# Kernel tuning notes

Measured on AMD Instinct MI355X. Metric: run time of the kernel, lower is better.

The kernel has to match this reference:

```python
"""Two-layer hybrid causal decoder trunk.

Layer 0 (even): RMSNorm -> one combined input projection whose columns are split
  between (A) a causal multi-scale pooling mixer (4 channel groups, trailing windows
  2/4/8/16, mean minus token, per-group linear map, per-channel scale) and (B) causal
  differential attention (4 heads, two softmax maps per head, learned lambda, partial
  rotary on the first quarter of each q/k head dim, per-head RMS sub-norm); the two
  head-group outputs are concatenated and mixed by one output projection; residual add.
Layer 1 (odd): RMSNorm -> (C) Conformer convolution module (pointwise+GLU, causal
  depthwise conv width 31, LayerNorm over channels, swish, pointwise); residual add.
Every layer: RMSNorm -> squared-ReLU MLP (hidden 4*D_MODEL); residual add.
Final RMSNorm.

Input  x: (BATCH, SEQ, D_MODEL) float32
Output  : (BATCH, SEQ, D_MODEL)
"""
import math
import jax, jax.numpy as jnp
from jax import lax

D_MODEL = 1024
BATCH = 4
SEQ = 8192
DEPTH = 2

N_EVEN = (DEPTH + 1) // 2
N_ODD = DEPTH // 2

POOL_WIDTH = D_MODEL // 2
POOL_WINDOWS = (2, 4, 8, 16)
N_POOL_GROUPS = len(POOL_WINDOWS)
POOL_GROUP = POOL_WIDTH // N_POOL_GROUPS

ATTN_WIDTH = D_MODEL - POOL_WIDTH
DA_HEAD_V = 128
DA_HEADS = ATTN_WIDTH // DA_HEAD_V
DA_HEAD_QK = DA_HEAD_V // 2
ROT_DIM = DA_HEAD_QK // 4
ROPE_THETA = 500000.0
Q_BLOCK = 128

IN_WIDTH = POOL_WIDTH + 3 * ATTN_WIDTH

CONV_WIDTH = D_MODEL
CONV_KERNEL = 31

D_FF = 4 * D_MODEL

RMS_EPS = 1e-6
LN_EPS = 1e-5
SUBLN_EPS = 1e-5


def rmsnorm(x, g, eps=RMS_EPS):
    xf = x.astype(jnp.float32)
    y = xf * lax.rsqrt(jnp.mean(xf * xf, axis=-1, keepdims=True) + eps)
    return (y * g.astype(jnp.float32)).astype(x.dtype)


def layernorm(x, g, b, eps=LN_EPS):
    xf = x.astype(jnp.float32)
    mu = jnp.mean(xf, axis=-1, keepdims=True)
    var = jnp.mean(jnp.square(xf - mu), axis=-1, keepdims=True)
    y = (xf - mu) * lax.rsqrt(var + eps)
    return (y * g.astype(jnp.float32) + b.astype(jnp.float32)).astype(x.dtype)


def rope_tables(S):
    pos = jnp.arange(S, dtype=jnp.float32)
    inv_freq = ROPE_THETA ** (-jnp.arange(0, ROT_DIM, 2, dtype=jnp.float32) / ROT_DIM)
    ang = pos[:, None] * inv_freq[None, :]
    return jnp.cos(ang), jnp.sin(ang)


def rope_partial(x, cos, sin):
    half = ROT_DIM // 2
    xr = x[..., :ROT_DIM].astype(jnp.float32)
    x1, x2 = xr[..., :half], xr[..., half:]
    c = cos[None, :, None, None, :]
    s = sin[None, :, None, None, :]
    rot = jnp.concatenate([x1 * c - x2 * s, x2 * c + x1 * s], axis=-1).astype(x.dtype)
    return jnp.concatenate([rot, x[..., ROT_DIM:]], axis=-1)


def multiscale_pool(u):
    B, S, _ = u.shape
    uf = u.astype(jnp.float32).reshape(B, S, N_POOL_GROUPS, POOL_GROUP)
    cs = jnp.cumsum(uf, axis=1)
    t = jnp.arange(S)
    outs = []
    for g, w in enumerate(POOL_WINDOWS):
        c = cs[:, :, g]
        prev = jnp.pad(c, ((0, 0), (w, 0), (0, 0)))[:, :S]
        cnt = jnp.minimum(t + 1, w).astype(jnp.float32)[None, :, None]
        outs.append((c - prev) / cnt - uf[:, :, g])
    return jnp.stack(outs, axis=2).astype(u.dtype)


def diff_attention(q, k, v, lam):
    B, S = q.shape[:2]
    nb = S // Q_BLOCK
    scale = DA_HEAD_QK ** -0.5
    qb = q.reshape(B, nb, Q_BLOCK, DA_HEADS, 2, DA_HEAD_QK).transpose(1, 0, 2, 3, 4, 5)
    k_pos = jnp.arange(S)

    def one_block(args):
        i, qi = args
        s = jnp.einsum('bqhcd,bkhcd->bhcqk', qi, k,
                       preferred_element_type=jnp.float32) * scale
        q_pos = i * Q_BLOCK + jnp.arange(Q_BLOCK)
        mask = k_pos[None, :] <= q_pos[:, None]
        s = jnp.where(mask, s, -jnp.inf)
        p = jax.nn.softmax(s, axis=-1)
        w = p[:, :, 0] - lam * p[:, :, 1]
        return jnp.einsum('bhqk,bkhe->bqhe', w.astype(v.dtype), v)

    out = lax.map(one_block, (jnp.arange(nb), qb))
    return out.transpose(1, 0, 2, 3, 4).reshape(B, S, DA_HEADS, DA_HEAD_V)


def pool_diff_mixer(h, layer_idx, cos, sin, w_in, pool_w, pool_scale,
                    lam_q1, lam_k1, lam_q2, lam_k2, subln, w_out):
    B, S, _ = h.shape
    z = h @ w_in
    u = z[..., :POOL_WIDTH]
    q = z[..., POOL_WIDTH:POOL_WIDTH + ATTN_WIDTH].reshape(B, S, DA_HEADS, 2, DA_HEAD_QK)
    k = z[..., POOL_WIDTH + ATTN_WIDTH:POOL_WIDTH + 2 * ATTN_WIDTH].reshape(
        B, S, DA_HEADS, 2, DA_HEAD_QK)
    v = z[..., POOL_WIDTH + 2 * ATTN_WIDTH:].reshape(B, S, DA_HEADS, DA_HEAD_V)

    pooled = multiscale_pool(u)
    a_out = jnp.einsum('bsgc,gcd->bsgd', pooled, pool_w).reshape(B, S, POOL_WIDTH)
    a_out = a_out * pool_scale

    q = rope_partial(q, cos, sin)
    k = rope_partial(k, cos, sin)
    lambda_init = 0.8 - 0.6 * math.exp(-0.3 * layer_idx)
    lam = (jnp.exp(jnp.sum(lam_q1.astype(jnp.float32) * lam_k1.astype(jnp.float32)))
           - jnp.exp(jnp.sum(lam_q2.astype(jnp.float32) * lam_k2.astype(jnp.float32)))
           + lambda_init)
    o = diff_attention(q, k, v, lam)
    o = rmsnorm(o, subln, SUBLN_EPS) * (1.0 - lambda_init)
    b_out = o.reshape(B, S, ATTN_WIDTH)

    return jnp.concatenate([a_out, b_out.astype(a_out.dtype)], axis=-1) @ w_out


def conformer_conv(h, pw1_w, pw1_b, dw_w, dw_b, ln_g, ln_b, pw2_w, pw2_b):
    a = h @ pw1_w + pw1_b
    g = a[..., :CONV_WIDTH] * jax.nn.sigmoid(a[..., CONV_WIDTH:])
    y = lax.conv_general_dilated(
        g, dw_w[:, None, :].astype(g.dtype), window_strides=(1,),
        padding=((CONV_KERNEL - 1, 0),),
        dimension_numbers=('NWC', 'WIO', 'NWC'),
        feature_group_count=CONV_WIDTH) + dw_b
    y = jax.nn.silu(layernorm(y, ln_g, ln_b))
    return y @ pw2_w + pw2_b


def sq_relu_mlp(h, w_up, w_down):
    return jnp.square(jax.nn.relu(h @ w_up)) @ w_down


def setup_inputs(seed: int = 0) -> dict:
    key = jax.random.key(seed)
    ks = iter(jax.random.split(key, 32))

    def nrm(shape, scale):
        return jax.random.normal(next(ks), shape, jnp.float32) * scale

    def gain(shape):
        return 1.0 + nrm(shape, 0.05)

    return {
        "x": nrm((BATCH, SEQ, D_MODEL), 1.0),
        "mix_norm": gain((DEPTH, D_MODEL)),
        "mlp_norm": gain((DEPTH, D_MODEL)),
        "w_up": nrm((DEPTH, D_MODEL, D_FF), D_MODEL ** -0.5),
        "w_down": nrm((DEPTH, D_FF, D_MODEL), D_FF ** -0.5),
        "final_norm": gain((D_MODEL,)),
        "w_in": nrm((N_EVEN, D_MODEL, IN_WIDTH), D_MODEL ** -0.5),
        "pool_w": nrm((N_EVEN, N_POOL_GROUPS, POOL_GROUP, POOL_GROUP), POOL_GROUP ** -0.5),
        "pool_scale": gain((N_EVEN, POOL_WIDTH)),
        "lam_q1": nrm((N_EVEN, DA_HEAD_QK), 0.1),
        "lam_k1": nrm((N_EVEN, DA_HEAD_QK), 0.1),
        "lam_q2": nrm((N_EVEN, DA_HEAD_QK), 0.1),
        "lam_k2": nrm((N_EVEN, DA_HEAD_QK), 0.1),
        "subln": gain((N_EVEN, DA_HEAD_V)),
        "w_out": nrm((N_EVEN, D_MODEL, D_MODEL), D_MODEL ** -0.5),
        "conv_pw1_w": nrm((N_ODD, D_MODEL, 2 * CONV_WIDTH), D_MODEL ** -0.5),
        "conv_pw1_b": nrm((N_ODD, 2 * CONV_WIDTH), 0.02),
        "conv_dw_w": nrm((N_ODD, CONV_KERNEL, CONV_WIDTH), CONV_KERNEL ** -0.5),
        "conv_dw_b": nrm((N_ODD, CONV_WIDTH), 0.02),
        "conv_ln_g": gain((N_ODD, CONV_WIDTH)),
        "conv_ln_b": nrm((N_ODD, CONV_WIDTH), 0.02),
        "conv_pw2_w": nrm((N_ODD, CONV_WIDTH, D_MODEL), CONV_WIDTH ** -0.5),
        "conv_pw2_b": nrm((N_ODD, D_MODEL), 0.02),
    }


def reference(x, mix_norm, mlp_norm, w_up, w_down, final_norm,
              w_in, pool_w, pool_scale, lam_q1, lam_k1, lam_q2, lam_k2, subln, w_out,
              conv_pw1_w, conv_pw1_b, conv_dw_w, conv_dw_b, conv_ln_g, conv_ln_b,
              conv_pw2_w, conv_pw2_b):
    S = x.shape[1]
    cos, sin = rope_tables(S)
    h = x
    for l in range(DEPTH):
        j = l // 2
        hn = rmsnorm(h, mix_norm[l])
        if l % 2 == 0:
            mix = pool_diff_mixer(hn, l, cos, sin, w_in[j], pool_w[j], pool_scale[j],
                                  lam_q1[j], lam_k1[j], lam_q2[j], lam_k2[j],
                                  subln[j], w_out[j])
        else:
            mix = conformer_conv(hn, conv_pw1_w[j], conv_pw1_b[j], conv_dw_w[j],
                                 conv_dw_b[j], conv_ln_g[j], conv_ln_b[j],
                                 conv_pw2_w[j], conv_pw2_b[j])
        h = h + mix.astype(h.dtype)
        h = h + sq_relu_mlp(rmsnorm(h, mlp_norm[l]), w_up[l], w_down[l]).astype(h.dtype)
    return rmsnorm(h, final_norm)
```

## Files before the change

### kernel.hip

```cpp
#include <hip/hip_runtime.h>
#include <hip/hip_cooperative_groups.h>
#include <cstdio>
#include <cstdint>
#include <cmath>
namespace cg = cooperative_groups;

__device__ __forceinline__ int opaque_tid() { int t = threadIdx.x; asm volatile("" : "+v"(t)); return t; }

namespace pg8 {
#define PG8_LAS __attribute__((address_space(3)))
typedef unsigned short bf16_t;
typedef short bf16x8 __attribute__((ext_vector_type(8)));
typedef float f32x4 __attribute__((ext_vector_type(4)));
typedef unsigned u32x4 __attribute__((ext_vector_type(4)));
constexpr int BM = 256, BK = 64, HALF = 128, HTB = HALF * BK * 2  , STAGE_BYTES = 8 * HTB, NXCD = 8, WGM = 8;

__host__ __device__ __forceinline__ int lds_byte(int r, int c) { const int st = (r >> 4) * 2 + (c >> 5), rr = r & 15, cc = c & 31, ob = rr * 64 + cc * 2; return st * 1024 + (ob ^ (((ob >> 9) & 1) << 5)); }
__host__ __device__ __forceinline__ void stage_rc(int b, int& R, int& C) { const int st = b / 1024, sb = b % 1024, swz = sb ^ (((sb >> 9) & 1) << 5); R = (st >> 1) * 16 + swz / 64; C = (st & 1) * 32 + (swz % 64) / 2; }
__host__ __device__ __forceinline__ int perm32(int rho) { const int n = rho >> 4, i = rho & 15; return 8 * (i >> 2) + 4 * n + (i & 3); }

struct Unit { int pm, pn; };
struct Gemm { const bf16_t* A; const bf16_t* Bt; int M, N, K; };

struct StaticOrder {
// ... 357 lines not shown
            const int pos = idx >> 3, i = idx & 7;
            const float angf = (float)pos * a.invf[i];
            const double ang = (double)angf;
            const double n = __builtin_rint(ang * 0.15915494309189535);
            const double y = ang - n * 6.283185307179586476925;
            const double y2 = y * y;
            double sp = 1.0, cp = 1.0;
#pragma unroll
            for (int k = 13; k >= 1; --k) { sp = 1.0 - sp * y2 / (double)((2 * k) * (2 * k + 1)); cp = 1.0 - cp * y2 / (double)((2 * k - 1) * (2 * k)); }
            rope[idx] = (float)cp; rope[65536 + idx] = (float)(y * sp);
        }
    }
    {
        bf16* XN = (bf16*)(ws + WS_AB);
        f32x4 gv[4];
#pragma unroll
        for (int j = 0; j < 4; ++j) gv[j] = ((const f32x4*)mix_norm)[lane + 64 * j];
        for (int m = gw; m < M; m += NGW) {
            const f32x4* xr = (const f32x4*)(x + (size_t)m * DM) + lane;
            f32x4 v[4]; float s = 0.f;
#pragma unroll
            for (int j = 0; j < 4; ++j) { v[j] = xr[64 * j]; s += (v[j][0] * v[j][0] + v[j][1] * v[j][1]) + (v[j][2] * v[j][2] + v[j][3] * v[j][3]); }
            const float inv = 1.0f / sqrtf(wave_sum(s) * (1.0f / DM) + 1e-6f);
            u32x2* o8 = (u32x2*)(XN + (size_t)m * DM) + lane;
#pragma unroll
            for (int j = 0; j < 4; ++j) { u32x2 o; o.x = pk2(v[j][0] * inv * gv[j][0], v[j][1] * inv * gv[j][1]); o.y = pk2(v[j][2] * inv * gv[j][2], v[j][3] * inv * gv[j][3]); o8[64 * j] = o; }
        }
    }
}

__device__ __forceinline__ void pool_phase(const bf16* U, bf16* CAT, int vcu, int G, int tid) {
    const int gt = vcu * (NWAVES * 64) + tid, NGT = G * NWAVES * 64;
    for (int it = gt; it < M * 64; it += NGT) {
        const int row = it >> 6, c8 = it & 63; const int t = row & (SEQ - 1); const int g = c8 >> 4; const int w = 2 << g;
        const int cnt = (t + 1 < w) ? (t + 1) : w;
        float s[8];
#pragma unroll
        for (int e = 0; e < 8; ++e) s[e] = 0.f;
        float tok[8];
        for (int j = 0; j < cnt; ++j) {
            const u32x4 v = *(const u32x4*)(U + (size_t)(row - j) * 512 + c8 * 8);
            const float f[8] = {bflo(v.x), bfhi(v.x), bflo(v.y), bfhi(v.y), bflo(v.z), bfhi(v.z), bflo(v.w), bfhi(v.w)};
#pragma unroll
            for (int e = 0; e < 8; ++e) { s[e] += f[e]; if (j == 0) tok[e] = f[e]; }
        }
        const float ic = 1.0f / (float)cnt;
        u32x4 o; o.x = pk2(s[0] * ic - tok[0], s[1] * ic - tok[1]); o.y = pk2(s[2] * ic - tok[2], s[3] * ic - tok[3]);
        o.z = pk2(s[4] * ic - tok[4], s[5] * ic - tok[5]); o.w = pk2(s[6] * ic - tok[6], s[7] * ic - tok[7]);
        *(u32x4*)(CAT + (size_t)row * 1024 + c8 * 8) = o;
    }
}

namespace att {
constexpr int KBUF = 0, VBUF = 32768, XOFF = 65536, WSF = 131072;
__device__ __forceinline__ int crow(int r, int hi) { return (r & 3) + 8 * (r >> 2) + 4 * hi; }
__device__ __forceinline__ void glds16(const void* gsrc, unsigned lds_dst) { unsigned keep;
    asm volatile("s_mov_b32 %0, m0\n\ts_mov_b32 m0, %2\n\ts_nop 0\n\tglobal_load_lds_dwordx4 %1, off\n\ts_mov_b32 m0, %0" : "=&s"(keep) : "v"(gsrc), "s"(lds_dst) : "memory"); }
typedef short v4i16_t __attribute__((ext_vector_type(4)));
__device__ __forceinline__ s16x4 vtr(LAS const unsigned char* p) { return __builtin_bit_cast(s16x4, __builtin_amdgcn_ds_read_tr16_b64_v4i16((LAS v4i16_t*)p)); }
#define MX3(a, b, c) __builtin_fmaxf(__builtin_fmaxf((a), (b)), (c))
__device__ __forceinline__ float rowmax(const f32x16& p0, const f32x16& p1) {
    float a = MX3(p0[0], p0[1], p1[0]), b = MX3(p0[2], p0[3], p1[1]); a = MX3(a, p1[2], p1[3]);
#pragma unroll
    for (int r = 4; r < 16; r += 4) { a = MX3(a, p0[r], p0[r + 1]); b = MX3(b, p0[r + 2], p0[r + 3]); a = MX3(a, p1[r], p1[r + 1]); b = MX3(b, p1[r + 2], p1[r + 3]); }
    float m = __builtin_fmaxf(a, b); auto rr = __builtin_amdgcn_permlane32_swap(__float_as_uint(m), __float_as_uint(m), false, false);
    return __builtin_fmaxf(__uint_as_float(rr[0]), __uint_as_float(rr[1]));
}
#define MFMA32(a, b, c) __builtin_amdgcn_mfma_f32_32x32x16_bf16(a, b, c, 0, 0, 0)

__device__ __forceinline__ void attn_unit(int b, int h, int qb, const bf16* Q, const bf16* K, const bf16* V, bf16* CAT, const float* subln, float lam, LAS unsigned char* lds) {
    const int tid = opaque_tid(), lane = tid & 63, r32 = lane & 31, hi = lane >> 5; const int wid = __builtin_amdgcn_readfirstlane(tid >> 6);
    const int comp = wid >> 2, wq = wid & 3;
    const size_t rowbase = (size_t)b * SEQ; const int q0 = qb * 128; const int NT = (q0 + 128) / 64;
    const unsigned lds0 = (unsigned)(size_t)lds;
    LAS float* wsf = (LAS float*)(lds + WSF) + wid * 64;
    const bf16* Qw = Q + (rowbase + q0 + wq * 32 + r32) * 512 + h * 128 + comp * 64;
    bf16x8 qr[4];
#pragma unroll
    for (int d0 = 0; d0 < 4; ++d0) qr[d0] = *(const bf16x8*)(Qw + d0 * 16 + hi * 8);
    const bf16* ksrc[2]; const bf16* vsrc[2]; unsigned kdst[2], vdst[2];
#pragma unroll
    for (int i = 0; i < 2; ++i) { const int p = 2 * wid + i; const int kc = p >> 3, ch = p & 7, db = p >> 2, rg = p & 3;
        ksrc[i] = K + (rowbase + lane) * 512 + h * 128 + kc * 64 + ch * 8; kdst[i] = lds0 + KBUF + kc * 8192 + ch * 1024;
        vsrc[i] = V + (rowbase + 16 * rg + (lane >> 2)) * 512 + h * 128 + db * 32 + (lane & 3) * 8; vdst[i] = lds0 + VBUF + db * 4096 + rg * 1024; }
#define DMA_TILE(t, buf) do { _Pragma("unroll") for (int i_ = 0; i_ < 2; ++i_) { \
        glds16(ksrc[i_] + (size_t)(t) * 64 * 512, (unsigned)__builtin_amdgcn_readfirstlane(kdst[i_] + (buf) * 16384)); \
        glds16(vsrc[i_] + (size_t)(t) * 64 * 512, (unsigned)__builtin_amdgcn_readfirstlane(vdst[i_] + (buf) * 16384)); } } while (0)
    f32x16 o[4];
#pragma unroll
    for (int d0 = 0; d0 < 4; ++d0) o[d0] = f32x16{};
    float mref = -INFINITY, l = 0.f;
    const int qrel = wq * 32 + r32;
    asm volatile("s_waitcnt vmcnt(0)" ::: "memory");
    DMA_TILE(0, 0);
    for (int t = 0; t < NT; ++t) {
        const int buf = t & 1;
        if (t + 1 < NT) { DMA_TILE(t + 1, buf ^ 1); asm volatile("s_waitcnt vmcnt(4)" ::: "memory"); }
        else { asm volatile("s_waitcnt vmcnt(0)" ::: "memory"); }
        __builtin_amdgcn_s_barrier(); asm volatile("" ::: "memory");
        LAS const unsigned char* kp = lds + KBUF + buf * 16384 + comp * 8192 + hi * 1024 + r32 * 16;
        f32x16 p0 = f32x16{}, p1 = f32x16{};
#pragma unroll
        for (int d0 = 0; d0 < 4; ++d0) {
            const bf16x8 k0 = *(LAS const bf16x8*)(kp + d0 * 2048), k1 = *(LAS const bf16x8*)(kp + d0 * 2048 + 512);
            p0 = MFMA32(k0, qr[d0], p0); p1 = MFMA32(k1, qr[d0], p1);
        }
        if (t >= NT - 2) {
            const int kb = 64 * (t - (NT - 2)) + 4 * hi;
#pragma unroll
            for (int r = 0; r < 16; ++r) { const int kv = kb + (r & 3) + 8 * (r >> 2); if (kv > qrel) p0[r] = -INFINITY; if (kv + 32 > qrel) p1[r] = -INFINITY; }
        }
        const float rm = rowmax(p0, p1);
        if (__any(rm > mref + 8.0f)) {
            const float mnew = __builtin_fmaxf(mref, rm); const float alpha = __builtin_amdgcn_exp2f(mref - mnew);
            mref = mnew; l *= alpha;
            if (hi == 0) wsf[r32] = alpha;
            LDS_WAIT();
#pragma unroll
            for (int r = 0; r < 16; ++r) { const float f = wsf[crow(r, hi)];
#pragma unroll
                for (int d0 = 0; d0 < 4; ++d0) o[d0][r] *= f; }
        }
        float sacc = 0.f;
#pragma unroll
        for (int r = 0; r < 16; ++r) { p0[r] = __builtin_amdgcn_exp2f(p0[r] - mref); p1[r] = __builtin_amdgcn_exp2f(p1[r] - mref); sacc += p0[r] + p1[r]; }
        l += sacc;
        bf16x8 pa[4];
        { u32x4 w;
          w.x = pk2(p0[0], p0[1]); w.y = pk2(p0[2], p0[3]); w.z = pk2(p0[4], p0[5]); w.w = pk2(p0[6], p0[7]); pa[0] = __builtin_bit_cast(bf16x8, w);
          w.x = pk2(p0[8], p0[9]); w.y = pk2(p0[10], p0[11]); w.z = pk2(p0[12], p0[13]); w.w = pk2(p0[14], p0[15]); pa[1] = __builtin_bit_cast(bf16x8, w);
          w.x = pk2(p1[0], p1[1]); w.y = pk2(p1[2], p1[3]); w.z = pk2(p1[4], p1[5]); w.w = pk2(p1[6], p1[7]); pa[2] = __builtin_bit_cast(bf16x8, w);
          w.x = pk2(p1[8], p1[9]); w.y = pk2(p1[10], p1[11]); w.z = pk2(p1[12], p1[13]); w.w = pk2(p1[14], p1[15]); pa[3] = __builtin_bit_cast(bf16x8, w); }
        LAS const unsigned char* vp = lds + VBUF + buf * 16384 + ((lane >> 4) & 1) * 32 + (lane & 3) * 8 + (4 * hi + ((lane & 15) >> 2)) * 64;
#pragma unroll
        for (int d0 = 0; d0 < 4; ++d0)
#pragma unroll
            for (int ks = 0; ks < 4; ++ks) {
                const s16x4 lo = vtr(vp + d0 * 4096 + ks * 1024), hh = vtr(vp + d0 * 4096 + ks * 1024 + 512);
                const bf16x8 vf = {lo[0], lo[1], lo[2], lo[3], hh[0], hh[1], hh[2], hh[3]};
                o[d0] = MFMA32(pa[ks], vf, o[d0]);
            }
        LDS_WAIT();
        __builtin_amdgcn_s_barrier(); asm volatile("" ::: "memory");
    }
#undef DMA_TILE
    { auto rr = __builtin_amdgcn_permlane32_swap(__float_as_uint(l), __float_as_uint(l), false, false); l = __uint_as_float(rr[0]) + __uint_as_float(rr[1]); }
    if (hi == 0) wsf[r32] = 1.0f / l;
    LDS_WAIT();
    float rli[16];
#pragma unroll
    for (int r = 0; r < 16; ++r) rli[r] = wsf[crow(r, hi)];
    LAS float* X = (LAS float*)(lds + XOFF);
    if (comp == 1) {
#pragma unroll
        for (int d0 = 0; d0 < 4; ++d0)
#pragma unroll
            for (int r = 0; r < 16; ++r) X[((wq * 4 + d0) * 16 + r) * 64 + lane] = lam * o[d0][r] * rli[r];
    }
    LDS_WAIT();
    __builtin_amdgcn_s_barrier(); asm volatile("" ::: "memory");
    if (comp == 0) {
        float ssq[16];
#pragma unroll
        for (int r = 0; r < 16; ++r) ssq[r] = 0.f;
#pragma unroll
        for (int d0 = 0; d0 < 4; ++d0)
#pragma unroll
            for (int r = 0; r < 16; ++r) { const float v = o[d0][r] * rli[r] - X[((wq * 4 + d0) * 16 + r) * 64 + lane]; o[d0][r] = v; ssq[r] += v * v; }
#pragma unroll
        for (int r = 0; r < 16; ++r) {
            float s = ssq[r];
            s += __shfl_xor(s, 1); s += __shfl_xor(s, 2); s += __shfl_xor(s, 4); s += __shfl_xor(s, 8); s += __shfl_xor(s, 16);
            ssq[r] = 0.8f / sqrtf(s * (1.0f / 128.0f) + 1e-5f);
        }
        bf16* Ow = CAT + (rowbase + q0 + wq * 32) * 1024 + 512 + h * 128 + r32;
#pragma unroll
        for (int d0 = 0; d0 < 4; ++d0) { const float gsub = subln[d0 * 32 + r32];
#pragma unroll
            for (int r = 0; r < 16; ++r) { const float y = o[d0][r] * ssq[r] * gsub; Ow[(size_t)crow(r, hi) * 1024 + d0 * 32] = (bf16)(pk2(y, 0.f) & 0xffffu); } }
    }
    LDS_WAIT();
    __builtin_amdgcn_s_barrier(); asm volatile("" ::: "memory");
}
}

__device__ __forceinline__ void conv_phase(LAS unsigned char* lds, const bf16* Gt, bf16* Y, const float* dw_w, const float* dw_b, const float* ln_g, const float* ln_b, int vcu, int G) {
    const int tid = opaque_tid(), lane = tid & 63; const int wid = tid >> 6;
    const int c0 = 2 * tid;
    LAS float* red = (LAS float*)(lds + 62 * 2048);
    LAS float* mr = (LAS float*)(lds + 62 * 2048 + 2048);
    const f32x2 bia = *(const f32x2*)(dw_b + c0), gam = *(const f32x2*)(ln_g + c0), bet = *(const f32x2*)(ln_b + c0);
    for (int tile = vcu; tile < 1024; tile += G) {
        const int b = tile >> 8, t0 = (tile & 255) * 32;
        const float* dww = dw_w; asm volatile("" : "+s"(dww));
#pragma unroll 4
        for (int p = tid; p < 62 * 128; p += NWAVES * 64) {
            const int rr = p >> 7, pc = p & 127; const int t = t0 - 30 + rr; u32x4 v = {0u, 0u, 0u, 0u};
            if (t >= 0) v = *(const u32x4*)(Gt + ((size_t)b * SEQ + t) * 1024 + pc * 8);
            *(LAS u32x4*)(lds + rr * 2048 + pc * 16) = v;
        }
        __syncthreads();
        f32x2 av[32];
#pragma unroll
        for (int tt = 0; tt < 32; ++tt) av[tt] = bia;
#pragma unroll
        for (int half = 0; half < 2; ++half) {
            const int j0 = half * 16, nj = half ? 15 : 16;
            f32x2 wv[16];
#pragma unroll
            for (int j = 0; j < 16; ++j) { if (j < nj) wv[j] = *(const f32x2*)(dww + (j0 + j) * 1024 + c0); else wv[j] = (f32x2){0.f, 0.f}; }
#pragma unroll
            for (int th = 0; th < 2; ++th) {
#pragma unroll
                for (int q = 0; q < 31; ++q) {
                    const int rr = 16 * th + j0 + q;
                    const unsigned v = *(LAS const unsigned*)(lds + rr * 2048 + tid * 4); const f32x2 x = {bflo(v), bfhi(v)};
#pragma unroll
                    for (int i = 0; i < 16; ++i) { const int j = q - i; if (j >= 0 && j < nj) av[16 * th + i] += wv[j] * x; }
                }
                asm volatile("" ::: "memory");
            }
        }
        float a0[32], a1[32];
#pragma unroll
        for (int tt = 0; tt < 32; ++tt) { a0[tt] = av[tt][0]; a1[tt] = av[tt][1]; }
        float st[32];
        { const bool bit = (lane & 32) != 0;
#pragma unroll
          for (int i = 0; i < 32; ++i) { const float s1 = a0[i] + a1[i], s2 = a0[i] * a0[i] + a1[i] * a1[i]; const float keep = bit ? s2 : s1, send = bit ? s1 : s2; st[i] = keep + __shfl_xor(send, 32); } }
#define TR_STEP(N) { const bool bit = (lane & N) != 0; _Pragma("unroll") for (int i = 0; i < N; ++i) { const float keep = bit ? st[i + N] : st[i], send = bit ? st[i] : st[i + N]; st[i] = keep + __shfl_xor(send, N); } }
        TR_STEP(16) TR_STEP(8) TR_STEP(4) TR_STEP(2) TR_STEP(1)
#undef TR_STEP
// ... 63 lines not shown

__device__ __forceinline__ XcdBarrier xcd_barrier_post(unsigned* bar, volatile LAS unsigned* st) {
    XcdBarrier b; b.bar = bar; b.x = xb_xcc_id(); b.st = st;
    if (threadIdx.x == 0) (void)xb_add(&bar[XB_XCNT(b.x)], 1u);
    return b;
}
__device__ __forceinline__ void xcd_barrier_complete(unsigned* bar, unsigned x, unsigned& nloc, unsigned& nx) {
    const unsigned G = gridDim.x * gridDim.y * gridDim.z;
    unsigned sum, cnt, mine, sp = 0u;
    for (;;) {
        sum = 0u; cnt = 0u; mine = 0u;
#pragma unroll
        for (unsigned j = 0; j < 16; ++j) { const unsigned c = xb_ld(&bar[XB_XCNT(j)]); sum += c; cnt += (c > 0u) ? 1u : 0u; mine = (j == x) ? c : mine; }
        if (sum == G) break;
        __builtin_amdgcn_s_sleep(1);
        if ((++sp & 255u) == 0u) { if (xb_ld(&bar[XB_TMO])) break; if (sp > XB_SPIN_CAP) { atomicAdd(&bar[XB_TMO], 1u); break; } }
    }
    nloc = mine > 0u ? mine : 1u; nx = cnt > 0u ? cnt : 1u;
}

__device__ __forceinline__ void xcd_barrier(const XcdBarrier& b) {
    asm volatile("s_waitcnt vmcnt(0)" ::: "memory");
    __syncthreads();
    if (threadIdx.x == 0) {
        unsigned* bar = b.bar;
        __builtin_amdgcn_s_waitcnt(0);
        unsigned nloc = b.st[0], nx = b.st[1];
        if (nloc == 0u) { xcd_barrier_complete(bar, b.x, nloc, nx); b.st[0] = nloc; b.st[1] = nx; }
        const unsigned old = xb_add(&bar[XB_XSUB(b.x)], 1u);
        const unsigned gen = old / nloc;
        if (old + 1u == (gen + 1u) * nloc) {
            __builtin_amdgcn_fence(__ATOMIC_RELEASE, "agent");
            asm volatile("s_waitcnt vmcnt(0)" ::: "memory");
            const unsigned og = xb_add(&bar[XB_TOP], 1u);
            const unsigned tg = og / nx;
            if (og + 1u == (tg + 1u) * nx) xb_add(&bar[XB_TOPGEN], 1u);
            else XB_SPIN(xb_ld(&bar[XB_TOPGEN]) == tg, bar);
            __builtin_amdgcn_fence(__ATOMIC_ACQUIRE, "agent");
            xb_add(&bar[XB_XGEN(b.x)], 1u);
            asm volatile("s_waitcnt vmcnt(0)" ::: "memory");
        } else {
            XB_SPIN(xb_ld(&bar[XB_XGEN(b.x)]) == gen, bar);
            __builtin_amdgcn_fence(__ATOMIC_ACQUIRE, "agent");
            asm volatile("s_waitcnt vmcnt(0)" ::: "memory");
        }
    }
    __syncthreads();
}

#ifndef PHASE_MASK
#define PHASE_MASK 0xfff
#endif
#define PH(k) ((PHASE_MASK >> (k)) & 1)
__global__ void __launch_bounds__(NWAVES * 64, 2) fwd_megakernel(Args args) {
    extern __shared__ __attribute__((aligned(16))) unsigned char lds_raw[];
    LAS unsigned char* lds = (LAS unsigned char*)lds_raw;
    cg::grid_group grid = cg::this_grid();
    const int tid = threadIdx.x, lane = tid & 63; const int wave = __builtin_amdgcn_readfirstlane(tid >> 6);
    const int G = gridDim.x; const int bx = blockIdx.x; const int vcu = (G % 8 == 0) ? (bx % 8) * (G / 8) + bx / 8 : bx;
    unsigned char* ws = args.ws;
#define WSP(T, off) ((T*)(ws + (off)))
    float* H = args.out;
    unsigned* barw = (unsigned*)(ws + WS_CTL);
    volatile LAS unsigned* bst = (volatile LAS unsigned*)(lds + MISC_OFF);
    if (threadIdx.x < 2) bst[threadIdx.x] = 0u;
    if (blockIdx.x == 0) for (int i = threadIdx.x; i < XCD_BAR_WORDS; i += NWAVES * 64) __hip_atomic_store(barw + i, 0u, __ATOMIC_RELAXED, __HIP_MEMORY_SCOPE_AGENT);
    if (PH(0)) { const int t_ = opaque_tid(); prologue(args, lds, vcu, G, __builtin_amdgcn_readfirstlane(t_ >> 6), t_ & 63); }
    grid.sync();
    const XcdBarrier xbar = xcd_barrier_post(barw, bst);
    if (PH(1)) { pg8::Gemm g{WSP(bf16, WS_AB), WSP(bf16, WS_WIN), M, INW, DM}; pg8::StaticOrder S; S.init(M, INW, G, bx); pg8::EpiIn E{WSP(bf16, WS_Z), WSP(float, WS_ROPE)};
      pg8::gemm_phase<pg8::EpiIn, pg8::StaticOrder, true, true>(lds, g, S, E); }
    xcd_barrier(xbar);
    if (PH(2)) {
        bf16* Z = WSP(bf16, WS_Z); bf16* CAT = WSP(bf16, WS_CAT);
        pool_phase(Z, CAT, vcu, G, opaque_tid());
        float sa = args.in[9][lane] * args.in[10][lane], sb = args.in[11][lane] * args.in[12][lane];
        sa = wave_sum(sa); sb = wave_sum(sb);
        const float lam = __builtin_amdgcn_exp2f(sa * 1.4426950408889634f) - __builtin_amdgcn_exp2f(sb * 1.4426950408889634f) + 0.2f;
        const bf16* Qp = Z + (size_t)M * 512; const bf16* Kp = Z + (size_t)2 * M * 512; const bf16* Vp = Z + (size_t)3 * M * 512;
        for (int u = vcu; u < 16 * 16; u += G) {
            const int bh = u >> 4, s = u & 15;
#pragma unroll 1
            for (int i = 0; i < 4; ++i) { const int qb = (i == 0) ? s : (i == 1) ? 31 - s : (i == 2) ? 32 + s : 63 - s;
                att::attn_unit(bh >> 2, bh & 3, qb, Qp, Kp, Vp, CAT, args.in[13], lam, lds); }
        }
    }
    xcd_barrier(xbar);
    if (PH(3)) { pg8::Gemm g{WSP(bf16, WS_CAT), WSP(bf16, WS_WCAT), M, DM, DM}; pg8::StaticOrder S; S.init(M, DM, G, bx); pg8::EpiRes E{args.in[0], H, WSP(bf16, WS_AB), nullptr, WSP(float, WS_SSP)};
      pg8::gemm_phase<pg8::EpiRes, pg8::StaticOrder, true, true>(lds, g, S, E); }
    xcd_barrier(xbar);
    if (PH(4)) { pg8::Gemm g{WSP(bf16, WS_AB), WSP(bf16, WS_WUP), M, DFF, DM}; pg8::StaticOrder S; S.init(M, DFF, G, bx); pg8::EpiUp E{WSP(bf16, WS_HID), WSP(float, WS_SSP)};
      pg8::gemm_phase<pg8::EpiUp, pg8::StaticOrder, true, true>(lds, g, S, E); }
    xcd_barrier(xbar);
    if (PH(5)) { pg8::Gemm g{WSP(bf16, WS_HID), WSP(bf16, WS_WDN), M, DM, DFF}; pg8::StaticOrder S; S.init(M, DM, G, bx); pg8::EpiRes E{H, H, WSP(bf16, WS_AB), nullptr, WSP(float, WS_SSP)};
      pg8::gemm_phase<pg8::EpiRes, pg8::StaticOrder, true, true>(lds, g, S, E); }
    xcd_barrier(xbar);
    if (PH(6)) { pg8::Gemm g{WSP(bf16, WS_AB), WSP(bf16, WS_PW1), M, INW, DM}; pg8::StaticOrder S; S.init(M, INW, G, bx); pg8::EpiGlu E{WSP(bf16, WS_G), WSP(float, WS_SSP), args.in[16]};
      pg8::gemm_phase<pg8::EpiGlu, pg8::StaticOrder, true, true>(lds, g, S, E); }
    xcd_barrier(xbar);
    if (PH(7)) conv_phase(lds, WSP(bf16, WS_G), WSP(bf16, WS_Y), args.in[17], args.in[18], args.in[19], args.in[20], vcu, G);
    xcd_barrier(xbar);
    if (PH(8)) { pg8::Gemm g{WSP(bf16, WS_Y), WSP(bf16, WS_PW2), M, DM, DM}; pg8::StaticOrder S; S.init(M, DM, G, bx); pg8::EpiRes E{H, H, WSP(bf16, WS_AB), args.in[22], WSP(float, WS_SSP)};
      pg8::gemm_phase<pg8::EpiRes, pg8::StaticOrder, true, true>(lds, g, S, E); }
    xcd_barrier(xbar);
    if (PH(9)) { pg8::Gemm g{WSP(bf16, WS_AB), WSP(bf16, WS_WUP) + (size_t)DFF * DM, M, DFF, DM}; pg8::StaticOrder S; S.init(M, DFF, G, bx); pg8::EpiUp E{WSP(bf16, WS_HID), WSP(float, WS_SSP)};
      pg8::gemm_phase<pg8::EpiUp, pg8::StaticOrder, true, true>(lds, g, S, E); }
    xcd_barrier(xbar);
    if (PH(10)) { pg8::Gemm g{WSP(bf16, WS_HID), WSP(bf16, WS_WDN) + (size_t)DM * DFF, M, DM, DFF}; pg8::StaticOrder S; S.init(M, DM, G, bx); pg8::EpiRes E{H, H, WSP(bf16, WS_AB), nullptr, WSP(float, WS_SSP)};
      pg8::gemm_phase<pg8::EpiRes, pg8::StaticOrder, true, true>(lds, g, S, E); }
    xcd_barrier(xbar);
    if (PH(11)) { const int t_ = opaque_tid(); final_phase(H, WSP(float, WS_SSP), args.in[5], vcu, G, __builtin_amdgcn_readfirstlane(t_ >> 6), t_ & 63); }
}

extern "C" void kernel_launch(void* const* d_in, const int* in_sizes, int n_in, void* d_out, int out_size, void* d_ws, size_t ws_size, hipStream_t stream) {
    static int grid = 0;
    if (grid == 0) {
        if (n_in != 23 || in_sizes[0] != M * DM || out_size != M * DM || ws_size < WS_END) { fprintf(stderr, "kernel_launch: unexpected shapes (n_in %d, in0 %d, out %d, ws %zu)\n", n_in, n_in > 0 ? in_sizes[0] : -1, out_size, ws_size); grid = -1; return; }
        int dev = 0, cus = 0, per_cu = 0;
        if (hipGetDevice(&dev) != hipSuccess || hipDeviceGetAttribute(&cus, hipDeviceAttributeMultiprocessorCount, dev) != hipSuccess) { grid = -1; return; }
        if (hipFuncSetAttribute((const void*)fwd_megakernel, hipFuncAttributeMaxDynamicSharedMemorySize, LDS_BYTES) != hipSuccess) { fprintf(stderr, "kernel_launch: hipFuncSetAttribute failed\n"); grid = -1; return; }
        if (hipOccupancyMaxActiveBlocksPerMultiprocessor(&per_cu, (const void*)fwd_megakernel, NWAVES * 64, LDS_BYTES) != hipSuccess || per_cu < 1) { fprintf(stderr, "kernel_launch: occupancy query says %d\n", per_cu); per_cu = 1; }
        (void)hipGetLastError();
        grid = cus * 1;
        fprintf(stderr, "kernel_launch: grid %d (cus %d, occupancy %d)\n", grid, cus, per_cu);
    }
    if (grid < 0) return;
    Args a{};
    for (int i = 0; i < 23; ++i) a.in[i] = (const float*)d_in[i];
    a.out = (float*)d_out; a.ws = (unsigned char*)d_ws;
    for (int i = 0; i < 8; ++i) a.invf[i] = (float)std::pow(500000.0, -(double)i / 8.0);
    void* kargs[] = {&a};
    hipError_t e = hipLaunchCooperativeKernel((const void*)fwd_megakernel, dim3(grid), dim3(NWAVES * 64), kargs, LDS_BYTES, stream);
    if (e != hipSuccess) fprintf(stderr, "kernel_launch: cooperative launch failed: %s (grid %d)\n", hipGetErrorString(e), grid);
}
```

Before: 2.357 ms.

## Software-pipeline differential attention: overlap QK of next tile with softmax and PV

Restructures the attention inner loop so the QK^T MFMAs for tile t+1 and the PV MFMAs for tile t-1 are interleaved with the rowmax/exp softmax work of tile t. It uses triple-buffered K/V LDS slots with staggered DMA and sched_barrier pinning to keep the interleaving. The aim is to hide the exp/VALU latency behind matrix-core work and to cut per-tile barrier stalls. In exchange it needs more registers and a more complex LDS layout, with the X scratch now aliasing the K buffer. A debug macro for repeating phases (PROBE_REPEAT) is also added but is off by default.

```diff
diff --git a/kernel.hip b/kernel.hip
--- a/kernel.hip
+++ b/kernel.hip
@@ -433,21 +433,78 @@
 }
 
 namespace att {
-constexpr int KBUF = 0, VBUF = 32768, XOFF = 65536, WSF = 131072;
+constexpr int KBUF = 0, VBUF = 49152, XOFF = 0, WSF = 98304, SLOT = 16384;
 __device__ __forceinline__ int crow(int r, int hi) { return (r & 3) + 8 * (r >> 2) + 4 * hi; }
 __device__ __forceinline__ void glds16(const void* gsrc, unsigned lds_dst) { unsigned keep;
     asm volatile("s_mov_b32 %0, m0\n\ts_mov_b32 m0, %2\n\ts_nop 0\n\tglobal_load_lds_dwordx4 %1, off\n\ts_mov_b32 m0, %0" : "=&s"(keep) : "v"(gsrc), "s"(lds_dst) : "memory"); }
 typedef short v4i16_t __attribute__((ext_vector_type(4)));
 __device__ __forceinline__ s16x4 vtr(LAS const unsigned char* p) { return __builtin_bit_cast(s16x4, __builtin_amdgcn_ds_read_tr16_b64_v4i16((LAS v4i16_t*)p)); }
 #define MX3(a, b, c) __builtin_fmaxf(__builtin_fmaxf((a), (b)), (c))
-__device__ __forceinline__ float rowmax(const f32x16& p0, const f32x16& p1) {
-    float a = MX3(p0[0], p0[1], p1[0]), b = MX3(p0[2], p0[3], p1[1]); a = MX3(a, p1[2], p1[3]);
-#pragma unroll
-    for (int r = 4; r < 16; r += 4) { a = MX3(a, p0[r], p0[r + 1]); b = MX3(b, p0[r + 2], p0[r + 3]); a = MX3(a, p1[r], p1[r + 1]); b = MX3(b, p1[r + 2], p1[r + 3]); }
-    float m = __builtin_fmaxf(a, b); auto rr = __builtin_amdgcn_permlane32_swap(__float_as_uint(m), __float_as_uint(m), false, false);
-    return __builtin_fmaxf(__uint_as_float(rr[0]), __uint_as_float(rr[1]));
-}
 #define MFMA32(a, b, c) __builtin_amdgcn_mfma_f32_32x32x16_bf16(a, b, c, 0, 0, 0)
+#define SBAR() __builtin_amdgcn_sched_barrier(0)
+#define PIN(x) asm volatile("" : "+v"(x))
+constexpr float THR = 8.0f;
+
+__device__ __forceinline__ bf16x8 vfrag(LAS const unsigned char* vp, int i) {
+    const int off = (i & 3) * 4096 + (i >> 2) * 1024;
+    const s16x4 lo = vtr(vp + off), hh = vtr(vp + off + 512);
+    return (bf16x8){lo[0], lo[1], lo[2], lo[3], hh[0], hh[1], hh[2], hh[3]};
+}
+__device__ __forceinline__ bf16x8 kfrag(LAS const unsigned char* kp, int j) {
+    return *(LAS const bf16x8*)(kp + (j >> 1) * 2048 + (j & 1) * 512);
+}
+#define SEL32(A, B, e) ((e) < 16 ? A[(e) & 15] : B[(e) & 15])
+
+template <bool DO_PV, bool DO_QK, bool BAND>
+__device__ __forceinline__ void step(f32x16& S0, f32x16& S1, f32x16& T0, f32x16& T1, f32x16 (&o)[4], u32x4 (&pw)[4], const bf16x8 (&qr)[4],
+                                     float& mref, float& l, float& alpha, bool& resc, LAS const unsigned char* kp, LAS const unsigned char* vp, int jb, int qrel, int hi) {
+    bf16x8 vf[16]; bf16x8 kf[8];
+    if (DO_PV) { vf[0] = vfrag(vp, 0); vf[1] = vfrag(vp, 1); }
+    if (BAND) {
+        const int kb = 64 * jb + 4 * hi;
+#pragma unroll
+        for (int r = 0; r < 16; ++r) { const int kv = kb + (r & 3) + 8 * (r >> 2); if (kv > qrel) S0[r] = -INFINITY; if (kv + 32 > qrel) S1[r] = -INFINITY; }
+    }
+    SBAR();
+    float ma = 0.f, mb = 0.f, rm = 0.f;
+#pragma unroll
+    for (int i = 0; i < 16; ++i) {
+        if (DO_PV) { if (i + 2 < 16) vf[i + 2] = vfrag(vp, i + 2); o[i & 3] = MFMA32(__builtin_bit_cast(bf16x8, pw[i >> 2]), vf[i], o[i & 3]); }
+        if (i == 0) { ma = MX3(S0[0], S0[1], S1[0]); mb = MX3(S0[2], S0[3], S1[1]); ma = MX3(ma, S1[2], S1[3]);
+                      ma = MX3(ma, S0[4], S0[5]); mb = MX3(mb, S0[6], S0[7]); PIN(ma); PIN(mb); }
+        else if (i == 1) { ma = MX3(ma, S1[4], S1[5]); mb = MX3(mb, S1[6], S1[7]); ma = MX3(ma, S0[8], S0[9]); mb = MX3(mb, S0[10], S0[11]); ma = MX3(ma, S1[8], S1[9]); PIN(ma); PIN(mb); }
+        else if (i == 2) { mb = MX3(mb, S1[10], S1[11]); ma = MX3(ma, S0[12], S0[13]); mb = MX3(mb, S0[14], S0[15]); ma = MX3(ma, S1[12], S1[13]); mb = MX3(mb, S1[14], S1[15]);
+                           rm = __builtin_fmaxf(ma, mb); PIN(rm); }
+        else if (i == 3) {
+            auto rr = __builtin_amdgcn_permlane32_swap(__float_as_uint(rm), __float_as_uint(rm), false, false);
+            rm = __builtin_fmaxf(__uint_as_float(rr[0]), __uint_as_float(rr[1]));
+            const bool grow = rm > mref + THR; const float mnew = grow ? rm : mref;
+            alpha = __builtin_amdgcn_exp2f(mref - mnew); l *= alpha; mref = mnew; resc = __any(grow);
+            PIN(mref); PIN(l);
+        }
+        if (i >= 3) {
+            const int e0 = ((i - 3) * 32) / 13, e1 = ((i - 2) * 32) / 13;
+#pragma unroll
+            for (int e = e0; e < e1; ++e) { if (e < 16) S0[e] = __builtin_amdgcn_exp2f(S0[e] - mref); else S1[e - 16] = __builtin_amdgcn_exp2f(S1[e - 16] - mref); }
+            PIN(S0); PIN(S1);
+        }
+        SBAR();
+    }
+    if (DO_QK) { kf[0] = kfrag(kp, 0); kf[1] = kfrag(kp, 1); T0 = f32x16{}; T1 = f32x16{}; }
+    float sacc = 0.f;
+#pragma unroll
+    for (int j = 0; j < 8; ++j) {
+        if (DO_QK) { if (j + 2 < 8) kf[j + 2] = kfrag(kp, j + 2); if (j & 1) T1 = MFMA32(kf[j], qr[j >> 1], T1); else T0 = MFMA32(kf[j], qr[j >> 1], T0); }
+        const int e = 4 * j;
+        const float x0 = SEL32(S0, S1, e), x1 = SEL32(S0, S1, e + 1), x2 = SEL32(S0, S1, e + 2), x3 = SEL32(S0, S1, e + 3);
+        sacc += x0; sacc += x1; sacc += x2; sacc += x3; PIN(sacc);
+        const unsigned w0 = pk2(x0, x1), w1 = pk2(x2, x3);
+        if (j & 1) { pw[j >> 1].z = w0; pw[j >> 1].w = w1; } else { pw[j >> 1].x = w0; pw[j >> 1].y = w1; }
+        PIN(pw[j >> 1]);
+        SBAR();
+    }
+    l += sacc;
+}
 
 __device__ __forceinline__ void attn_unit(int b, int h, int qb, const bf16* Q, const bf16* K, const bf16* V, bf16* CAT, const float* subln, float lam, LAS unsigned char* lds) {
     const int tid = opaque_tid(), lane = tid & 63, r32 = lane & 31, hi = lane >> 5; const int wid = __builtin_amdgcn_readfirstlane(tid >> 6);
@@ -464,79 +521,74 @@
     for (int i = 0; i < 2; ++i) { const int p = 2 * wid + i; const int kc = p >> 3, ch = p & 7, db = p >> 2, rg = p & 3;
         ksrc[i] = K + (rowbase + lane) * 512 + h * 128 + kc * 64 + ch * 8; kdst[i] = lds0 + KBUF + kc * 8192 + ch * 1024;
         vsrc[i] = V + (rowbase + 16 * rg + (lane >> 2)) * 512 + h * 128 + db * 32 + (lane & 3) * 8; vdst[i] = lds0 + VBUF + db * 4096 + rg * 1024; }
-#define DMA_TILE(t, buf) do { _Pragma("unroll") for (int i_ = 0; i_ < 2; ++i_) { \
-        glds16(ksrc[i_] + (size_t)(t) * 64 * 512, (unsigned)__builtin_amdgcn_readfirstlane(kdst[i_] + (buf) * 16384)); \
-        glds16(vsrc[i_] + (size_t)(t) * 64 * 512, (unsigned)__builtin_amdgcn_readfirstlane(vdst[i_] + (buf) * 16384)); } } while (0)
+#define DMA_K(t) do { const unsigned so_ = (unsigned)(((t) % 3) * SLOT); _Pragma("unroll") for (int i_ = 0; i_ < 2; ++i_) glds16(ksrc[i_] + (size_t)(t) * 64 * 512, (unsigned)__builtin_amdgcn_readfirstlane(kdst[i_] + so_)); } while (0)
+#define DMA_V(t) do { const unsigned so_ = (unsigned)(((t) % 3) * SLOT); _Pragma("unroll") for (int i_ = 0; i_ < 2; ++i_) glds16(vsrc[i_] + (size_t)(t) * 64 * 512, (unsigned)__builtin_amdgcn_readfirstlane(vdst[i_] + so_)); } while (0)
     f32x16 o[4];
 #pragma unroll
     for (int d0 = 0; d0 < 4; ++d0) o[d0] = f32x16{};
-    float mref = -INFINITY, l = 0.f;
+    float mref = -INFINITY, l = 0.f, alpha = 1.f; bool resc = false;
     const int qrel = wq * 32 + r32;
+    u32x4 pw[4];
+#pragma unroll
+    for (int k = 0; k < 4; ++k) pw[k] = (u32x4){0u, 0u, 0u, 0u};
+    LAS const unsigned char* kbase = lds + KBUF + comp * 8192 + hi * 1024 + r32 * 16;
+    LAS const unsigned char* vbase = lds + VBUF + ((lane >> 4) & 1) * 32 + (lane & 3) * 8 + (4 * hi + ((lane & 15) >> 2)) * 64;
     asm volatile("s_waitcnt vmcnt(0)" ::: "memory");
-    DMA_TILE(0, 0);
-    for (int t = 0; t < NT; ++t) {
-        const int buf = t & 1;
-        if (t + 1 < NT) { DMA_TILE(t + 1, buf ^ 1); asm volatile("s_waitcnt vmcnt(4)" ::: "memory"); }
-        else { asm volatile("s_waitcnt vmcnt(0)" ::: "memory"); }
-        __builtin_amdgcn_s_barrier(); asm volatile("" ::: "memory");
-        LAS const unsigned char* kp = lds + KBUF + buf * 16384 + comp * 8192 + hi * 1024 + r32 * 16;
-        f32x16 p0 = f32x16{}, p1 = f32x16{};
-#pragma unroll
-        for (int d0 = 0; d0 < 4; ++d0) {
-            const bf16x8 k0 = *(LAS const bf16x8*)(kp + d0 * 2048), k1 = *(LAS const bf16x8*)(kp + d0 * 2048 + 512);
-            p0 = MFMA32(k0, qr[d0], p0); p1 = MFMA32(k1, qr[d0], p1);
-        }
-        if (t >= NT - 2) {
-            const int kb = 64 * (t - (NT - 2)) + 4 * hi;
-#pragma unroll
-            for (int r = 0; r < 16; ++r) { const int kv = kb + (r & 3) + 8 * (r >> 2); if (kv > qrel) p0[r] = -INFINITY; if (kv + 32 > qrel) p1[r] = -INFINITY; }
-        }
-        const float rm = rowmax(p0, p1);
-        if (__any(rm > mref + 8.0f)) {
-            const float mnew = __builtin_fmaxf(mref, rm); const float alpha = __builtin_amdgcn_exp2f(mref - mnew);
-            mref = mnew; l *= alpha;
-            if (hi == 0) wsf[r32] = alpha;
-            LDS_WAIT();
-#pragma unroll
-            for (int r = 0; r < 16; ++r) { const float f = wsf[crow(r, hi)];
-#pragma unroll
-                for (int d0 = 0; d0 < 4; ++d0) o[d0][r] *= f; }
-        }
-        float sacc = 0.f;
-#pragma unroll
-        for (int r = 0; r < 16; ++r) { p0[r] = __builtin_amdgcn_exp2f(p0[r] - mref); p1[r] = __builtin_amdgcn_exp2f(p1[r] - mref); sacc += p0[r] + p1[r]; }
-        l += sacc;
-        bf16x8 pa[4];
-        { u32x4 w;
-          w.x = pk2(p0[0], p0[1]); w.y = pk2(p0[2], p0[3]); w.z = pk2(p0[4], p0[5]); w.w = pk2(p0[6], p0[7]); pa[0] = __builtin_bit_cast(bf16x8, w);
-          w.x = pk2(p0[8], p0[9]); w.y = pk2(p0[10], p0[11]); w.z = pk2(p0[12], p0[13]); w.w = pk2(p0[14], p0[15]); pa[1] = __builtin_bit_cast(bf16x8, w);
-          w.x = pk2(p1[0], p1[1]); w.y = pk2(p1[2], p1[3]); w.z = pk2(p1[4], p1[5]); w.w = pk2(p1[6], p1[7]); pa[2] = __builtin_bit_cast(bf16x8, w);
-          w.x = pk2(p1[8], p1[9]); w.y = pk2(p1[10], p1[11]); w.z = pk2(p1[12], p1[13]); w.w = pk2(p1[14], p1[15]); pa[3] = __builtin_bit_cast(bf16x8, w); }
-        LAS const unsigned char* vp = lds + VBUF + buf * 16384 + ((lane >> 4) & 1) * 32 + (lane & 3) * 8 + (4 * hi + ((lane & 15) >> 2)) * 64;
-#pragma unroll
-        for (int d0 = 0; d0 < 4; ++d0)
-#pragma unroll
-            for (int ks = 0; ks < 4; ++ks) {
-                const s16x4 lo = vtr(vp + d0 * 4096 + ks * 1024), hh = vtr(vp + d0 * 4096 + ks * 1024 + 512);
-                const bf16x8 vf = {lo[0], lo[1], lo[2], lo[3], hh[0], hh[1], hh[2], hh[3]};
-                o[d0] = MFMA32(pa[ks], vf, o[d0]);
-            }
-        LDS_WAIT();
-        __builtin_amdgcn_s_barrier(); asm volatile("" ::: "memory");
-    }
-#undef DMA_TILE
+    DMA_K(0); DMA_V(0); DMA_K(1); if (2 < NT) DMA_K(2);
+    if (2 < NT) asm volatile("s_waitcnt vmcnt(6)" ::: "memory"); else asm volatile("s_waitcnt vmcnt(4)" ::: "memory");
+    __builtin_amdgcn_s_barrier(); asm volatile("" ::: "memory");
+    f32x16 SA = f32x16{}, SB = f32x16{}, TA, TB;
+#pragma unroll
+    for (int j = 0; j < 8; ++j) { const bf16x8 kf = kfrag(kbase, j); if (j & 1) SB = MFMA32(kf, qr[j >> 1], SB); else SA = MFMA32(kf, qr[j >> 1], SA); }
+    if (2 < NT) asm volatile("s_waitcnt vmcnt(2) lgkmcnt(0)" ::: "memory"); else asm volatile("s_waitcnt vmcnt(0) lgkmcnt(0)" ::: "memory");
+    __builtin_amdgcn_s_barrier(); asm volatile("" ::: "memory");
+#define ITER(DP, DQ, BD, S0_, S1_, T0_, T1_, t_, jb_) do { const int tt_ = (t_); \
+        int nfl_ = 0; if (tt_ + 3 < NT) { DMA_K(tt_ + 3); nfl_ += 2; } if (tt_ + 1 < NT) { DMA_V(tt_ + 1); nfl_ += 2; } \
+        int ko_ = ((tt_ + 1) % 3) * SLOT, vo_ = ((tt_ + 2) % 3) * SLOT; asm volatile("" : "+s"(ko_), "+s"(vo_));     \
+        step<DP, DQ, BD>(S0_, S1_, T0_, T1_, o, pw, qr, mref, l, alpha, resc, kbase + ko_, vbase + vo_, (jb_), qrel, hi); \
+        if (nfl_ == 4) asm volatile("s_waitcnt vmcnt(4) lgkmcnt(0)" ::: "memory"); else if (nfl_ == 2) asm volatile("s_waitcnt vmcnt(2) lgkmcnt(0)" ::: "memory"); else asm volatile("s_waitcnt vmcnt(0) lgkmcnt(0)" ::: "memory"); \
+        __builtin_amdgcn_s_barrier(); asm volatile("" ::: "memory"); \
+        if (resc) { if (hi == 0) wsf[r32] = alpha; LDS_WAIT(); \
+            _Pragma("unroll") for (int r = 0; r < 16; ++r) { const float f_ = wsf[crow(r, hi)]; _Pragma("unroll") for (int d0 = 0; d0 < 4; ++d0) o[d0][r] *= f_; } } \
+    } while (0)
+    if (NT == 2) {
+        ITER(false, true, true, SA, SB, TA, TB, 0, 0);
+        ITER(true, false, true, TA, TB, SA, SB, 1, 1);
+    } else {
+        ITER(false, true, false, SA, SB, TA, TB, 0, 0);
+        ITER(true, true, false, TA, TB, SA, SB, 1, 0);
+        for (int t = 2; t < NT - 2; t += 2) {
+            ITER(true, true, false, SA, SB, TA, TB, t, 0);
+            ITER(true, true, false, TA, TB, SA, SB, t + 1, 0);
+        }
+        ITER(true, true, true, SA, SB, TA, TB, NT - 2, 0);
+        ITER(true, false, true, TA, TB, SA, SB, NT - 1, 1);
+    }
+#undef ITER
+    {
+        int vo_ = ((NT - 1) % 3) * SLOT; asm volatile("" : "+s"(vo_));
+        LAS const unsigned char* vp = vbase + vo_;
+#pragma unroll
+        for (int i = 0; i < 16; ++i) o[i & 3] = MFMA32(__builtin_bit_cast(bf16x8, pw[i >> 2]), vfrag(vp, i), o[i & 3]);
+    }
+    LDS_WAIT();
+    __builtin_amdgcn_s_barrier(); asm volatile("" ::: "memory");
+#undef DMA_K
+#undef DMA_V
+    const int tid2 = opaque_tid(), lane2 = tid2 & 63, r32b = lane2 & 31, hib = lane2 >> 5;
+    LAS float* wsf2 = (LAS float*)(lds + WSF) + __builtin_amdgcn_readfirstlane(tid2 >> 6) * 64;
     { auto rr = __builtin_amdgcn_permlane32_swap(__float_as_uint(l), __float_as_uint(l), false, false); l = __uint_as_float(rr[0]) + __uint_as_float(rr[1]); }
-    if (hi == 0) wsf[r32] = 1.0f / l;
+    if (hib == 0) wsf2[r32b] = 1.0f / l;
     LDS_WAIT();
     float rli[16];
 #pragma unroll
-    for (int r = 0; r < 16; ++r) rli[r] = wsf[crow(r, hi)];
+    for (int r = 0; r < 16; ++r) rli[r] = wsf2[crow(r, hib)];
     LAS float* X = (LAS float*)(lds + XOFF);
     if (comp == 1) {
 #pragma unroll
         for (int d0 = 0; d0 < 4; ++d0)
 #pragma unroll
-            for (int r = 0; r < 16; ++r) X[((wq * 4 + d0) * 16 + r) * 64 + lane] = lam * o[d0][r] * rli[r];
+            for (int r = 0; r < 16; ++r) X[((wq * 4 + d0) * 16 + r) * 64 + lane2] = lam * o[d0][r] * rli[r];
     }
     LDS_WAIT();
     __builtin_amdgcn_s_barrier(); asm volatile("" ::: "memory");
@@ -547,18 +599,18 @@
 #pragma unroll
         for (int d0 = 0; d0 < 4; ++d0)
 #pragma unroll
-            for (int r = 0; r < 16; ++r) { const float v = o[d0][r] * rli[r] - X[((wq * 4 + d0) * 16 + r) * 64 + lane]; o[d0][r] = v; ssq[r] += v * v; }
+            for (int r = 0; r < 16; ++r) { const float v = o[d0][r] * rli[r] - X[((wq * 4 + d0) * 16 + r) * 64 + lane2]; o[d0][r] = v; ssq[r] += v * v; }
 #pragma unroll
         for (int r = 0; r < 16; ++r) {
             float s = ssq[r];
             s += __shfl_xor(s, 1); s += __shfl_xor(s, 2); s += __shfl_xor(s, 4); s += __shfl_xor(s, 8); s += __shfl_xor(s, 16);
             ssq[r] = 0.8f / sqrtf(s * (1.0f / 128.0f) + 1e-5f);
         }
-        bf16* Ow = CAT + (rowbase + q0 + wq * 32) * 1024 + 512 + h * 128 + r32;
-#pragma unroll
-        for (int d0 = 0; d0 < 4; ++d0) { const float gsub = subln[d0 * 32 + r32];
-#pragma unroll
-            for (int r = 0; r < 16; ++r) { const float y = o[d0][r] * ssq[r] * gsub; Ow[(size_t)crow(r, hi) * 1024 + d0 * 32] = (bf16)(pk2(y, 0.f) & 0xffffu); } }
+        bf16* Ow = CAT + (rowbase + q0 + wq * 32) * 1024 + 512 + h * 128 + r32b;
+#pragma unroll
+        for (int d0 = 0; d0 < 4; ++d0) { const float gsub = subln[d0 * 32 + r32b];
+#pragma unroll
+            for (int r = 0; r < 16; ++r) { const float y = o[d0][r] * ssq[r] * gsub; Ow[(size_t)crow(r, hib) * 1024 + d0 * 32] = (bf16)(pk2(y, 0.f) & 0xffffu); } }
     }
     LDS_WAIT();
     __builtin_amdgcn_s_barrier(); asm volatile("" ::: "memory");
@@ -728,6 +780,10 @@
 #define PHASE_MASK 0xfff
 #endif
 #define PH(k) ((PHASE_MASK >> (k)) & 1)
+#ifndef PROBE_REPEAT
+#define PROBE_REPEAT -1
+#endif
+#define REP(k) for (int rep_ = 0; rep_ < ((k) == PROBE_REPEAT ? 2 : 1); ++rep_)
 __global__ void __launch_bounds__(NWAVES * 64, 2) fwd_megakernel(Args args) {
     extern __shared__ __attribute__((aligned(16))) unsigned char lds_raw[];
     LAS unsigned char* lds = (LAS unsigned char*)lds_raw;
@@ -741,13 +797,13 @@
     volatile LAS unsigned* bst = (volatile LAS unsigned*)(lds + MISC_OFF);
     if (threadIdx.x < 2) bst[threadIdx.x] = 0u;
     if (blockIdx.x == 0) for (int i = threadIdx.x; i < XCD_BAR_WORDS; i += NWAVES * 64) __hip_atomic_store(barw + i, 0u, __ATOMIC_RELAXED, __HIP_MEMORY_SCOPE_AGENT);
-    if (PH(0)) { const int t_ = opaque_tid(); prologue(args, lds, vcu, G, __builtin_amdgcn_readfirstlane(t_ >> 6), t_ & 63); }
+    REP(0) if (PH(0)) { const int t_ = opaque_tid(); prologue(args, lds, vcu, G, __builtin_amdgcn_readfirstlane(t_ >> 6), t_ & 63); }
     grid.sync();
     const XcdBarrier xbar = xcd_barrier_post(barw, bst);
-    if (PH(1)) { pg8::Gemm g{WSP(bf16, WS_AB), WSP(bf16, WS_WIN), M, INW, DM}; pg8::StaticOrder S; S.init(M, INW, G, bx); pg8::EpiIn E{WSP(bf16, WS_Z), WSP(float, WS_ROPE)};
+    REP(1) if (PH(1)) { pg8::Gemm g{WSP(bf16, WS_AB), WSP(bf16, WS_WIN), M, INW, DM}; pg8::StaticOrder S; S.init(M, INW, G, bx); pg8::EpiIn E{WSP(bf16, WS_Z), WSP(float, WS_ROPE)};
       pg8::gemm_phase<pg8::EpiIn, pg8::StaticOrder, true, true>(lds, g, S, E); }
     xcd_barrier(xbar);
-    if (PH(2)) {
+    REP(2) if (PH(2)) {
         bf16* Z = WSP(bf16, WS_Z); bf16* CAT = WSP(bf16, WS_CAT);
         pool_phase(Z, CAT, vcu, G, opaque_tid());
         float sa = args.in[9][lane] * args.in[10][lane], sb = args.in[11][lane] * args.in[12][lane];
@@ -762,27 +818,27 @@
         }
     }
     xcd_barrier(xbar);
-    if (PH(3)) { pg8::Gemm g{WSP(bf16, WS_CAT), WSP(bf16, WS_WCAT), M, DM, DM}; pg8::StaticOrder S; S.init(M, DM, G, bx); pg8::EpiRes E{args.in[0], H, WSP(bf16, WS_AB), nullptr, WSP(float, WS_SSP)};
+    REP(3) if (PH(3)) { pg8::Gemm g{WSP(bf16, WS_CAT), WSP(bf16, WS_WCAT), M, DM, DM}; pg8::StaticOrder S; S.init(M, DM, G, bx); pg8::EpiRes E{args.in[0], H, WSP(bf16, WS_AB), nullptr, WSP(float, WS_SSP)};
       pg8::gemm_phase<pg8::EpiRes, pg8::StaticOrder, true, true>(lds, g, S, E); }
     xcd_barrier(xbar);
-    if (PH(4)) { pg8::Gemm g{WSP(bf16, WS_AB), WSP(bf16, WS_WUP), M, DFF, DM}; pg8::StaticOrder S; S.init(M, DFF, G, bx); pg8::EpiUp E{WSP(bf16, WS_HID), WSP(float, WS_SSP)};
+    REP(4) if (PH(4)) { pg8::Gemm g{WSP(bf16, WS_AB), WSP(bf16, WS_WUP), M, DFF, DM}; pg8::StaticOrder S; S.init(M, DFF, G, bx); pg8::EpiUp E{WSP(bf16, WS_HID), WSP(float, WS_SSP)};
       pg8::gemm_phase<pg8::EpiUp, pg8::StaticOrder, true, true>(lds, g, S, E); }
     xcd_barrier(xbar);
-    if (PH(5)) { pg8::Gemm g{WSP(bf16, WS_HID), WSP(bf16, WS_WDN), M, DM, DFF}; pg8::StaticOrder S; S.init(M, DM, G, bx); pg8::EpiRes E{H, H, WSP(bf16, WS_AB), nullptr, WSP(float, WS_SSP)};
+    REP(5) if (PH(5)) { pg8::Gemm g{WSP(bf16, WS_HID), WSP(bf16, WS_WDN), M, DM, DFF}; pg8::StaticOrder S; S.init(M, DM, G, bx); pg8::EpiRes E{H, H, WSP(bf16, WS_AB), nullptr, WSP(float, WS_SSP)};
       pg8::gemm_phase<pg8::EpiRes, pg8::StaticOrder, true, true>(lds, g, S, E); }
     xcd_barrier(xbar);
-    if (PH(6)) { pg8::Gemm g{WSP(bf16, WS_AB), WSP(bf16, WS_PW1), M, INW, DM}; pg8::StaticOrder S; S.init(M, INW, G, bx); pg8::EpiGlu E{WSP(bf16, WS_G), WSP(float, WS_SSP), args.in[16]};
+    REP(6) if (PH(6)) { pg8::Gemm g{WSP(bf16, WS_AB), WSP(bf16, WS_PW1), M, INW, DM}; pg8::StaticOrder S; S.init(M, INW, G, bx); pg8::EpiGlu E{WSP(bf16, WS_G), WSP(float, WS_SSP), args.in[16]};
       pg8::gemm_phase<pg8::EpiGlu, pg8::StaticOrder, true, true>(lds, g, S, E); }
     xcd_barrier(xbar);
-    if (PH(7)) conv_phase(lds, WSP(bf16, WS_G), WSP(bf16, WS_Y), args.in[17], args.in[18], args.in[19], args.in[20], vcu, G);
-    xcd_barrier(xbar);
-    if (PH(8)) { pg8::Gemm g{WSP(bf16, WS_Y), WSP(bf16, WS_PW2), M, DM, DM}; pg8::StaticOrder S; S.init(M, DM, G, bx); pg8::EpiRes E{H, H, WSP(bf16, WS_AB), args.in[22], WSP(float, WS_SSP)};
+    REP(7) if (PH(7)) conv_phase(lds, WSP(bf16, WS_G), WSP(bf16, WS_Y), args.in[17], args.in[18], args.in[19], args.in[20], vcu, G);
+    xcd_barrier(xbar);
+    REP(8) if (PH(8)) { pg8::Gemm g{WSP(bf16, WS_Y), WSP(bf16, WS_PW2), M, DM, DM}; pg8::StaticOrder S; S.init(M, DM, G, bx); pg8::EpiRes E{H, H, WSP(bf16, WS_AB), args.in[22], WSP(float, WS_SSP)};
       pg8::gemm_phase<pg8::EpiRes, pg8::StaticOrder, true, true>(lds, g, S, E); }
     xcd_barrier(xbar);
-    if (PH(9)) { pg8::Gemm g{WSP(bf16, WS_AB), WSP(bf16, WS_WUP) + (size_t)DFF * DM, M, DFF, DM}; pg8::StaticOrder S; S.init(M, DFF, G, bx); pg8::EpiUp E{WSP(bf16, WS_HID), WSP(float, WS_SSP)};
+    REP(9) if (PH(9)) { pg8::Gemm g{WSP(bf16, WS_AB), WSP(bf16, WS_WUP) + (size_t)DFF * DM, M, DFF, DM}; pg8::StaticOrder S; S.init(M, DFF, G, bx); pg8::EpiUp E{WSP(bf16, WS_HID), WSP(float, WS_SSP)};
       pg8::gemm_phase<pg8::EpiUp, pg8::StaticOrder, true, true>(lds, g, S, E); }
     xcd_barrier(xbar);
-    if (PH(10)) { pg8::Gemm g{WSP(bf16, WS_HID), WSP(bf16, WS_WDN) + (size_t)DM * DFF, M, DM, DFF}; pg8::StaticOrder S; S.init(M, DM, G, bx); pg8::EpiRes E{H, H, WSP(bf16, WS_AB), nullptr, WSP(float, WS_SSP)};
+    REP(10) if (PH(10)) { pg8::Gemm g{WSP(bf16, WS_HID), WSP(bf16, WS_WDN) + (size_t)DM * DFF, M, DM, DFF}; pg8::StaticOrder S; S.init(M, DM, G, bx); pg8::EpiRes E{H, H, WSP(bf16, WS_AB), nullptr, WSP(float, WS_SSP)};
       pg8::gemm_phase<pg8::EpiRes, pg8::StaticOrder, true, true>(lds, g, S, E); }
     xcd_barrier(xbar);
     if (PH(11)) { const int t_ = opaque_tid(); final_phase(H, WSP(float, WS_SSP), args.in[5], vcu, G, __builtin_amdgcn_readfirstlane(t_ >> 6), t_ & 63); }
```

New measurement: 2.250 ms. 1.05x faster.
